# Kernel tuning notes

Measured on AMD Instinct MI355X. Metric: run time of the kernel, lower is better.

## Reference

```python
import jax, jax.numpy as jnp
from jax import lax
import numpy as np

D_MODEL = 1024
BATCH = 8
SEQ = 4096
DEPTH = 4

HEAD_DIM = 64
N_HEADS_GROUP = 4
GROUP_WIDTH = N_HEADS_GROUP * HEAD_DIM
N_MIXERS = 4
D_MIX = N_MIXERS * GROUP_WIDTH
D_PLE = 256

RWKV_DECAY_RANK = 32
RWKV_ICL_RANK = 32
RWKV_GATE_RANK = 64
RWKV_GN_EPS = 64e-5
RWKV_WIDTHS = (GROUP_WIDTH, GROUP_WIDTH, GROUP_WIDTH, RWKV_DECAY_RANK, RWKV_ICL_RANK, RWKV_GATE_RANK)
D_IN_A = 3 * GROUP_WIDTH + RWKV_DECAY_RANK + RWKV_ICL_RANK + RWKV_GATE_RANK

GLA_KEY_DIM = 32
GLA_QK_WIDTH = N_HEADS_GROUP * GLA_KEY_DIM
GLA_GATE_RANK = 16
GLA_TAU = 16.0
GLA_CHUNK = 64
GLA_WIDTHS = (GLA_QK_WIDTH, GLA_QK_WIDTH, GROUP_WIDTH, GLA_GATE_RANK, GROUP_WIDTH)
D_IN_B = 2 * GLA_QK_WIDTH + 2 * GROUP_WIDTH + GLA_GATE_RANK

MLSTM_CONV = 4
MLSTM_CHUNK = 64
MLSTM_WIDTHS = (GROUP_WIDTH, GROUP_WIDTH, GROUP_WIDTH, GROUP_WIDTH, N_HEADS_GROUP, N_HEADS_GROUP)
D_IN_C = 4 * GROUP_WIDTH + 2 * N_HEADS_GROUP

MLA_Q_RANK = 256
MLA_KV_RANK = 128
MLA_NOPE = 64
MLA_ROPE = 32
MLA_V = HEAD_DIM
MLA_WIDTHS = (MLA_Q_RANK, MLA_KV_RANK, MLA_ROPE)
D_IN_D = MLA_Q_RANK + MLA_KV_RANK + MLA_ROPE
ROPE_THETA = 10000.0
ATTN_BLOCK = 128

D_IN = D_IN_A + D_IN_B + D_IN_C + D_IN_D

N_EXPERT_GROUPS = 4
EXPERTS_PER_GROUP = 8
N_EXPERTS = N_EXPERT_GROUPS * EXPERTS_PER_GROUP
TOP_K = 2
D_EXPERT = 512
MOE_BLOCK = 256

DN_ALPHA = (2.0 * DEPTH) ** 0.25
DN_BETA = (8.0 * DEPTH) ** -0.25
LN_EPS = 1e-5
NORM_EPS = 1e-6


def split_last(t, widths):
    return jnp.split(t, np.cumsum(widths)[:-1].tolist(), axis=-1)


def heads(t, d):
    return t.reshape(t.shape[:-1] + (t.shape[-1] // d, d))


def layer_norm(x, g, b, eps):
    xf = x.astype(jnp.float32)
    xc = xf - jnp.mean(xf, axis=-1, keepdims=True)
    y = xc * lax.rsqrt(jnp.mean(xc * xc, axis=-1, keepdims=True) + eps) * g
    if b is not None:
        y = y + b
    return y.astype(x.dtype)


def rms_norm(x, g, eps):
    xf = x.astype(jnp.float32)
    return (xf * lax.rsqrt(jnp.mean(xf * xf, axis=-1, keepdims=True) + eps) * g).astype(x.dtype)


def token_shift(x):
    return jnp.pad(x, ((0, 0), (1, 0), (0, 0)))[:, :-1]


def causal_depthwise_conv(x, w, b):
    width, ch = w.shape
    y = lax.conv_general_dilated(x, w[:, None, :].astype(x.dtype), window_strides=(1,),
                                 padding=((width - 1, 0),), dimension_numbers=('NWC', 'WIO', 'NWC'),
                                 feature_group_count=ch)
    return y + b


def rope_cos_sin(positions):
    inv_freq = ROPE_THETA ** (-jnp.arange(0, MLA_ROPE, 2, dtype=jnp.float32) / MLA_ROPE)
    ang = positions.astype(jnp.float32)[..., None] * inv_freq
    return jnp.cos(ang), jnp.sin(ang)


def apply_rope(x, cos, sin):
    x1, x2 = jnp.split(x, 2, axis=-1)
    return jnp.concatenate([x1 * cos - x2 * sin, x1 * sin + x2 * cos], axis=-1).astype(x.dtype)


def rwkv7_scan(r, w, k, v, a, b):
    bsz, _, nh, n = r.shape

    def step(state, inp):
        r_t, w_t, k_t, v_t, a_t, b_t = inp
        sa = jnp.einsum('bhvk,bhk->bhv', state, a_t)
        state = state * w_t[:, :, None, :] + sa[..., None] * b_t[:, :, None, :] + v_t[..., None] * k_t[:, :, None, :]
        return state, jnp.einsum('bhvk,bhk->bhv', state, r_t)

    seq = tuple(jnp.moveaxis(t, 1, 0) for t in (r, w, k, v, a, b))
    _, y = lax.scan(step, jnp.zeros((bsz, nh, n, n), jnp.float32), seq)
    return jnp.moveaxis(y, 0, 1)


def rwkv7_group(u, mu, w0, w_up, a0, a_up, g_up, k_k, k_a, r_k, gn_g, gn_b):
    bsz, s, _ = u.shape
    u = u + (token_shift(u) - u) * mu
    r, k, v, wd, ad, gd = split_last(u, RWKV_WIDTHS)
    log_neg_logw = -jax.nn.softplus(-(w0 + jnp.tanh(wd) @ w_up)) - 0.5
    decay = jnp.exp(-jnp.exp(log_neg_logw.astype(jnp.float32)))
    a = jax.nn.sigmoid(a0 + ad @ a_up)
    g = jax.nn.sigmoid(gd) @ g_up
    kk = heads(k * k_k, HEAD_DIM).astype(jnp.float32)
    kk = kk / jnp.maximum(jnp.sqrt(jnp.sum(kk * kk, axis=-1, keepdims=True)), 1e-12)
    k = k * (1.0 + (a - 1.0) * k_a)
    rh, kh, vh, ah = (heads(t, HEAD_DIM).astype(jnp.float32) for t in (r, k, v, a))
    y = rwkv7_scan(rh, heads(decay, HEAD_DIM), kh, vh, -kk, kk * ah)
    y = layer_norm(y, gn_g.reshape(N_HEADS_GROUP, HEAD_DIM), gn_b.reshape(N_HEADS_GROUP, HEAD_DIM), RWKV_GN_EPS)
    y = y + jnp.sum(rh * kh * r_k, axis=-1, keepdims=True) * vh
    return (y.reshape(bsz, s, GROUP_WIDTH) * g).astype(u.dtype)


def gla_chunked(q, k, v, log_a):
    bsz, s, nh, dk = q.shape
    dv = v.shape[-1]
    n = s // GLA_CHUNK

    def chunks(t):
        return jnp.moveaxis(t.astype(jnp.float32).reshape(bsz, n, GLA_CHUNK, nh, t.shape[-1]), 1, 0)

    causal = jnp.tril(jnp.ones((GLA_CHUNK, GLA_CHUNK), dtype=bool))[None, :, :, None, None]

    def step(state, inp):
        qc, kc, vc, lac = inp
        b = jnp.cumsum(lac, axis=1)
        rel = jnp.exp(jnp.where(causal, b[:, :, None] - b[:, None, :], -jnp.inf))
        scores = jnp.einsum('bihd,bjhd,bijhd->bhij', qc, kc, rel)
        o = jnp.einsum('bhij,bjhv->bihv', scores, vc) + jnp.einsum('bihd,bhdv->bihv', qc * jnp.exp(b), state)
        b_end = b[:, -1]
        state = state * jnp.exp(b_end)[..., None] + jnp.einsum('bjhd,bjhv->bhdv', kc * jnp.exp(b_end[:, None] - b), vc)
        return state, o

    _, o = lax.scan(step, jnp.zeros((bsz, nh, dk, dv), jnp.float32), (chunks(q), chunks(k), chunks(v), chunks(log_a)))
    return jnp.moveaxis(o, 0, 1).reshape(bsz, s, nh, dv)


def gla_group(u, alpha_up, alpha_b, norm_g):
    bsz, s, _ = u.shape
    q, k, v, ad, gate = split_last(u, GLA_WIDTHS)
    log_a = jax.nn.log_sigmoid((ad @ alpha_up + alpha_b).astype(jnp.float32)) / GLA_TAU
    o = gla_chunked(heads(q, GLA_KEY_DIM) * GLA_KEY_DIM ** -0.5, heads(k, GLA_KEY_DIM),
                    heads(v, HEAD_DIM), heads(log_a, GLA_KEY_DIM))
    o = rms_norm(o, norm_g.reshape(N_HEADS_GROUP, HEAD_DIM), NORM_EPS)
    return (o.reshape(bsz, s, GROUP_WIDTH) * jax.nn.silu(gate)).astype(u.dtype)


def mlstm_chunked(q, k, v, log_i, log_f):
    bsz, s, nh, d = q.shape
    c = MLSTM_CHUNK
    n = s // c

    def chunks(t):
        return jnp.moveaxis(t.reshape((bsz, n, c) + t.shape[2:]), 1, 0)

    causal = jnp.tril(jnp.ones((c, c), dtype=bool))

    def step(carry, inp):
        mem, nrm, m = carry
        qc, kc, vc, li, lf = inp
        li = jnp.swapaxes(li, 1, 2)
        f_cum = jnp.cumsum(jnp.swapaxes(lf, 1, 2), axis=-1)
        log_w = jnp.where(causal, f_cum[..., :, None] - f_cum[..., None, :] + li[..., None, :], -jnp.inf)
        log_carry = f_cum + m[..., None]
        m_row = jnp.maximum(jnp.max(log_w, axis=-1), log_carry)
        sc = jnp.einsum('bihd,bjhd->bhij', qc, kc) * jnp.exp(log_w - m_row[..., None])
        w_c = jnp.exp(log_carry - m_row)
        num = jnp.einsum('bhij,bjhd->bhid', sc, vc) + w_c[..., None] * jnp.einsum('bihd,bhde->bhie', qc, mem)
        den = jnp.sum(sc, axis=-1) + w_c * jnp.einsum('bihd,bhd->bhi', qc, nrm)
        h = num / jnp.maximum(jnp.abs(den), jnp.exp(-m_row))[..., None]
        f_end = f_cum[..., -1]
        log_kv = f_end[..., None] - f_cum + li
        m_new = jnp.maximum(f_end + m, jnp.max(log_kv, axis=-1))
        kw = jnp.exp(log_kv - m_new[..., None])
        carry_decay = jnp.exp(f_end + m - m_new)
        mem = carry_decay[..., None, None] * mem + jnp.einsum('bhj,bjhd,bjhe->bhde', kw, kc, vc)
        nrm = carry_decay[..., None] * nrm + jnp.einsum('bhj,bjhd->bhd', kw, kc)
        return (mem, nrm, m_new), jnp.swapaxes(h, 1, 2)

    init = (jnp.zeros((bsz, nh, d, d), jnp.float32), jnp.zeros((bsz, nh, d), jnp.float32),
            jnp.zeros((bsz, nh), jnp.float32))
    _, h = lax.scan(step, init, tuple(chunks(t) for t in (q, k, v, log_i, log_f)))
    return jnp.moveaxis(h, 0, 1).reshape(bsz, s, nh, d)


def mlstm_group(u, conv_w, conv_b, i_b, f_b, norm_g):
    bsz, s, _ = u.shape
    q, k, v, o, ig, fg = split_last(u, MLSTM_WIDTHS)
    qk = jax.nn.silu(causal_depthwise_conv(jnp.concatenate([q, k], axis=-1), conv_w, conv_b))
    q, k = jnp.split(qk, 2, axis=-1)
    log_i = (ig + i_b).astype(jnp.float32)
    log_f = jax.nn.log_sigmoid((fg + f_b).astype(jnp.float32))
    h = mlstm_chunked(heads(q, HEAD_DIM).astype(jnp.float32),
                      heads(k, HEAD_DIM).astype(jnp.float32) * HEAD_DIM ** -0.5,
                      heads(v, HEAD_DIM).astype(jnp.float32), log_i, log_f)
    h = layer_norm(h, norm_g.reshape(N_HEADS_GROUP, HEAD_DIM), None, LN_EPS)
    return (h.reshape(bsz, s, GROUP_WIDTH) * jax.nn.sigmoid(o)).astype(u.dtype)


def mla_group(u, cos, sin, q_norm_g, w_uq, kv_norm_g, w_ukv):
    bsz, s, _ = u.shape
    cq, ckv, kr = split_last(u, MLA_WIDTHS)
    q = heads(rms_norm(cq, q_norm_g, NORM_EPS) @ w_uq, MLA_NOPE + MLA_ROPE)
    kv = heads(rms_norm(ckv, kv_norm_g, NORM_EPS) @ w_ukv, MLA_NOPE + MLA_V)
    q_nope, q_rope = jnp.split(q, [MLA_NOPE], axis=-1)
    k_nope, v = jnp.split(kv, [MLA_NOPE], axis=-1)
# ... rest of the reference not shown
```

## Files before the change

### kernel.hip

```cpp
#ifndef CPU_TEST
#include <hip/hip_runtime.h>
#include <cstdio>
#include <cstdint>
#define HD __device__ __forceinline__
#define HDM __device__ __forceinline__
#define LANES 64
#else
#include <cmath>
#include <cstdio>
#include <cstdint>
#include <cstring>
#include <algorithm>
#define HD static inline
#define HDM inline
#define LANES 1
#endif

#define ONE_LAUNCH 1
#ifndef CFG_SMALL
constexpr int BATCH = 8, SEQ = 4096, DM = 1024, DEPTH = 4, DPLE = 256, DEXP = 512;
#else
constexpr int BATCH = 2, SEQ = 256, DM = 128, DEPTH = 2, DPLE = 32, DEXP = 128;
#endif
constexpr int T = BATCH * SEQ;
constexpr int DMIX = 1024, GW = 256, HD64 = 64, NH = 4;
constexpr int DIN = 3128, DINP = 3328;
constexpr int UA = 0, UA_R = 0, UA_K = 256, UA_V = 512, UA_WD = 768, UA_AD = 800, UA_GD = 832, DINA = 896;
constexpr int UB = 896, UB_Q = 896, UB_K = 1024, UB_V = 1152, UB_AD = 1408, UB_G = 1424;
constexpr int UC = 1680, UC_Q = 1680, UC_K = 1936, UC_V = 2192, UC_O = 2448, UC_IG = 2704, UC_FG = 2708;
constexpr int UD = 2712, UD_CQ = 2712, UD_CKV = 2968, UD_KR = 3096;
constexpr int NEXP = 32, NGRP = 4, EPG = 8;
constexpr int MAXROWS = 2 * T + NEXP * 256;
constexpr float DN_ALPHA = 1.681792830507429f;
constexpr float LN_EPS = 1e-5f, NORM_EPS = 1e-6f, RWKV_GN_EPS = 64e-5f;
static_assert(DEPTH == 4 || DEPTH == 2, "alpha below assumes depth");
HD float dn_alpha() { return DEPTH == 4 ? 1.681792830507429f : 1.4142135623730951f; }

enum { I_X = 0, I_P, I_POS, I_WIN, I_MU, I_W0, I_WUP, I_A0, I_AUP, I_GUP, I_KK, I_KA, I_RK, I_GNG, I_GNB, I_GLA_UP, I_GLA_B, I_GLA_G,
       I_CONVW, I_CONVB, I_IB, I_FB, I_MLN_G, I_QNG, I_WUQ, I_KVNG, I_WUKV, I_WOUT, I_LN1G, I_LN1B, I_WRG, I_BRG, I_WRE, I_BRE,
       I_WG, I_WU, I_WD, I_PLEG, I_PLEBG, I_PLEW, I_LN2G, I_LN2B, N_IN };

typedef unsigned short bf16_t;
HD float bf2f(bf16_t h) { unsigned u = (unsigned)h << 16; return __builtin_bit_cast(float, u); }
HD bf16_t f2bf(float f) { unsigned u = __builtin_bit_cast(unsigned, f); return (bf16_t)((u + 0x7fffu + ((u >> 16) & 1u)) >> 16); }
HD unsigned pk2(float lo, float hi) { return (unsigned)f2bf(lo) | ((unsigned)f2bf(hi) << 16); }
typedef float f4v __attribute__((vector_size(16)));
typedef unsigned u4v __attribute__((vector_size(16)));
HD void ld8bf(const bf16_t* p, float* o) { const u4v w = *(const u4v*)p;
    for (int j = 0; j < 4; ++j) { o[2 * j] = __builtin_bit_cast(float, w[j] << 16); o[2 * j + 1] = __builtin_bit_cast(float, w[j] & 0xffff0000u); } }
HD void st8bf(bf16_t* p, const float* a) { u4v w; for (int j = 0; j < 4; ++j) w[j] = pk2(a[2 * j], a[2 * j + 1]); *(u4v*)p = w; }

constexpr size_t MiB = (size_t)1 << 20;
constexpr size_t al256(size_t x) { return (x + 255) & ~(size_t)255; }
constexpr size_t WS_CTL = 0, CTL_BYTES = 1 * MiB;
constexpr size_t WS_WIN = WS_CTL + CTL_BYTES;
constexpr size_t WS_WOUT = WS_WIN + al256((size_t)DINP * DM * 2);
constexpr size_t WS_WPG = WS_WOUT + al256((size_t)DM * DMIX * 2);
constexpr size_t WS_WP = WS_WPG + al256((size_t)DM * DM * 2);
constexpr size_t WS_WGU = WS_WP + al256((size_t)DM * DPLE * 2);
constexpr size_t WS_WD = WS_WGU + al256((size_t)NEXP * 2 * DEXP * DM * 2);
constexpr size_t WS_X = WS_WD + al256((size_t)NEXP * DM * DEXP * 2);
constexpr size_t WS_XB = WS_X + al256((size_t)T * DM * 4);
constexpr size_t WS_U = WS_XB + al256((size_t)T * DM * 2);
constexpr size_t WS_MIX = WS_U + al256((size_t)T * DINP * 2);
constexpr size_t WS_PB = WS_MIX + al256((size_t)T * DMIX * 2);
constexpr size_t WS_WUQ = WS_PB + al256((size_t)T * DPLE * 2);
constexpr size_t WS_WUKV = WS_WUQ + al256((size_t)512 * 256 * 2);
constexpr size_t WS_ROPE = WS_WUKV + al256((size_t)512 * 256 * 2);
constexpr size_t WS_RSTD = WS_ROPE + al256((size_t)T * 32 * 4);
constexpr size_t WS_SCR = WS_RSTD + al256((size_t)T * 2 * 4);
constexpr size_t TV = al256((size_t)T * GW * 4);
constexpr size_t WS_RW_R = WS_SCR, WS_RW_W = WS_RW_R + TV, WS_RW_K = WS_RW_W + TV, WS_RW_V = WS_RW_K + TV, WS_RW_A = WS_RW_V + TV,
                 WS_RW_B = WS_RW_A + TV, WS_RW_G = WS_RW_B + TV;
constexpr size_t WS_RW_PL = WS_RW_R, WS_RW_RY = WS_RW_R + (size_t)16 * MiB;
constexpr size_t WS_RW_QG = WS_RW_W, WS_RW_Y0 = WS_RW_K, WS_RW_GC = WS_RW_V;
static_assert(TV >= (size_t)32 * MiB || T < 32768, "chunk buffers alias the f32 field region");
constexpr size_t WS_YA = WS_RW_G + TV, WS_YB = WS_YA + TV, WS_YC = WS_YB + TV;
constexpr size_t WS_DEN = WS_YC + TV;
constexpr size_t WS_QK = WS_DEN + al256((size_t)T * 4 * 4);
constexpr size_t WS_GA = WS_QK + al256((size_t)T * 512 * 4);
constexpr size_t WS_LG = WS_GA + al256((size_t)T * 128 * 4);
constexpr size_t WS_AQ = WS_LG + al256((size_t)T * 8 * 4);
constexpr size_t WS_AK = WS_AQ + al256((size_t)T * 384 * 2);
constexpr size_t WS_AV = WS_AK + al256((size_t)T * 384 * 2);
constexpr size_t WS_RW_GG = WS_AV + al256((size_t)T * 256 * 2);
constexpr size_t WS_RW_VS = WS_RW_GG + al256((size_t)T * 256 * 2);
constexpr size_t WS_RW_BON = WS_RW_VS + al256((size_t)T * 256 * 2);
constexpr size_t WS_GLA_BLOB = WS_QK;
constexpr size_t WS_ML_BLOB = WS_RW_A;
constexpr size_t WS_MIXER_END = WS_RW_BON + al256((size_t)T * 4 * 4);
constexpr size_t WS_XG = WS_SCR;
constexpr size_t WS_H = WS_XG + al256((size_t)MAXROWS * DM * 2);
constexpr size_t WS_YBUF = WS_H + al256((size_t)MAXROWS * DEXP * 2);
constexpr size_t WS_PP = WS_YBUF + al256((size_t)2 * T * DM * 2);
constexpr size_t WS_TOKINFO = WS_PP + al256((size_t)T * DM * 2);
constexpr size_t WS_LIST = WS_TOKINFO + al256((size_t)T * 16);
constexpr size_t WS_ROWINFO = WS_LIST + al256((size_t)NEXP * T * 4);
constexpr size_t WS_ROWGATE = WS_ROWINFO + al256((size_t)MAXROWS * 4);
constexpr size_t WS_MOE_END = WS_ROWGATE + al256((size_t)MAXROWS * 4);
constexpr size_t WS_END = WS_MIXER_END > WS_MOE_END ? WS_MIXER_END : WS_MOE_END;
constexpr int CW_BAR = 4096;
constexpr int CW_ATT = 8192;
constexpr int CW_CNT = 16384;

struct Ctx {
    const void* in[N_IN];
    float* out;
    unsigned char* ws;
};
#ifndef CPU_TEST
typedef const __attribute__((address_space(4))) Ctx& CtxRef;
#else
typedef CtxRef CtxRef;
#endif
#define INF(i) ((const float*)C.in[i])
#define WSP(T_, off) ((T_*)(C.ws + (off)))

#ifndef CPU_TEST
HD float dpp_f(float v, int sel) { const int x = __builtin_bit_cast(int, v); int y;
    if (sel == 0) y = __builtin_amdgcn_update_dpp(0, x, 0xB1, 0xF, 0xF, true);
    else if (sel == 1) y = __builtin_amdgcn_update_dpp(0, x, 0x4E, 0xF, 0xF, true);
    else if (sel == 2) y = __builtin_amdgcn_update_dpp(0, x, 0x141, 0xF, 0xF, true);
    else y = __builtin_amdgcn_update_dpp(0, x, 0x140, 0xF, 0xF, true);
    return __builtin_bit_cast(float, y); }
HD float wave_sum(float v) {
    v += dpp_f(v, 0); v += dpp_f(v, 1); v += dpp_f(v, 2); v += dpp_f(v, 3);
    const int x = __builtin_bit_cast(int, v);
    return (__builtin_bit_cast(float, __builtin_amdgcn_readlane(x, 0)) + __builtin_bit_cast(float, __builtin_amdgcn_readlane(x, 16))) +
           (__builtin_bit_cast(float, __builtin_amdgcn_readlane(x, 32)) + __builtin_bit_cast(float, __builtin_amdgcn_readlane(x, 48))); }
HD float wave_max(float v) {
    v = fmaxf(v, dpp_f(v, 0)); v = fmaxf(v, dpp_f(v, 1)); v = fmaxf(v, dpp_f(v, 2)); v = fmaxf(v, dpp_f(v, 3));
    const int x = __builtin_bit_cast(int, v);
    return fmaxf(fmaxf(__builtin_bit_cast(float, __builtin_amdgcn_readlane(x, 0)), __builtin_bit_cast(float, __builtin_amdgcn_readlane(x, 16))),
                 fmaxf(__builtin_bit_cast(float, __builtin_amdgcn_readlane(x, 32)), __builtin_bit_cast(float, __builtin_amdgcn_readlane(x, 48)))); }
HD unsigned atom_add(unsigned* p, unsigned v) { return atomicAdd(p, v); }
#define WSYNC() __builtin_amdgcn_wave_barrier(); asm volatile("s_waitcnt lgkmcnt(0)" ::: "memory")
typedef __attribute__((address_space(3))) float* wsh_t;
#else
HD float wave_sum(float v) { return v; }
HD float wave_max(float v) { return v; }
HD unsigned atom_add(unsigned* p, unsigned v) { unsigned o = *p; *p += v; return o; }
#define WSYNC()
typedef float* wsh_t;
#endif
HD float sigmoidf_(float x) { return 1.f / (1.f + expf(-x)); }
#ifndef CPU_TEST
HD float softplusf_(float x) { return x > 15.f ? x : __logf(1.f + __expf(x)); }
#else
HD float softplusf_(float x) { return x > 20.f ? x : (x < -20.f ? expf(x) : log1pf(expf(x))); }
#endif
HD float siluf_(float x) { return x * sigmoidf_(x); }

HD int rowmap(int mode, int n) { return mode == 0 ? n : (mode == 1 ? (n >> 7) * 256 + (n & 127) : (n >> 7) * 256 + 128 + (n & 127)); }
HD void transpose_item(const float* W, int K, int N, int ldw, bf16_t* WT, int ldk, int mode, int item, int lane, wsh_t scr) {
    const int nblk = (N + 31) / 32, kb = item / nblk, nb = item % nblk, k0 = 64 * kb, n0 = 32 * nb;
    for (int idx = lane; idx < 2048; idx += LANES) { const int kk = idx >> 5, nn = idx & 31; const int n = n0 + nn;
        scr[kk * 33 + nn] = (n < N) ? W[(size_t)(k0 + kk) * ldw + n] : 0.f; }
    WSYNC();
    for (int idx = lane; idx < 256; idx += LANES) { const int n = idx >> 3, c = idx & 7;
        unsigned o[4];
        for (int j = 0; j < 4; ++j) o[j] = pk2(scr[(8 * c + 2 * j) * 33 + n], scr[(8 * c + 2 * j + 1) * 33 + n]);
        unsigned* dst = (unsigned*)(WT + (size_t)rowmap(mode, n0 + n) * ldk + k0 + 8 * c);
        dst[0] = o[0]; dst[1] = o[1]; dst[2] = o[2]; dst[3] = o[3]; }
    WSYNC();
}
HD void stage_convert(CtxRef C, int l, int gw, int ngw, int lane, wsh_t scr) {
    constexpr int NB_IN = DINP / 32;
    constexpr int I_IN = (DM / 64) * NB_IN, I_OUT = (DMIX / 64) * (DM / 32), I_PG = (DM / 64) * (DM / 32), I_PW = (DPLE / 64 > 0 ? DPLE / 64 : 1) * (DM / 32);
    constexpr int I_G1 = (DM / 64) * (DEXP / 32), I_D1 = (DEXP / 64) * (DM / 32);
    constexpr int NIT = I_IN + I_OUT + I_PG + I_PW + NEXP * (2 * I_G1 + I_D1);
    static_assert(DPLE % 32 == 0 && DEXP % 64 == 0, "shapes");
    for (int it = gw; it < NIT; it += ngw) {
        int r = it;
        if (r < I_IN) {
            const int nblk = NB_IN, kb = r / nblk, nb = r % nblk, k0 = 64 * kb, n0 = 32 * nb;
            const float* W = INF(I_WIN) + (size_t)l * DM * DIN; bf16_t* WT = WSP(bf16_t, WS_WIN);
            for (int idx = lane; idx < 2048; idx += LANES) { const int kk = idx >> 5, nn = idx & 31; const int n = n0 + nn;
                scr[kk * 33 + nn] = (n < DIN) ? W[(size_t)(k0 + kk) * DIN + n] : 0.f; }
            WSYNC();
            for (int idx = lane; idx < 256; idx += LANES) { const int n = idx >> 3, c = idx & 7; unsigned o[4];
                for (int j = 0; j < 4; ++j) o[j] = pk2(scr[(8 * c + 2 * j) * 33 + n], scr[(8 * c + 2 * j + 1) * 33 + n]);
                unsigned* dst = (unsigned*)(WT + (size_t)(n0 + n) * DM + k0 + 8 * c); dst[0] = o[0]; dst[1] = o[1]; dst[2] = o[2]; dst[3] = o[3]; }
            WSYNC();
            continue; }
        r -= I_IN;
        if (r < I_OUT) { transpose_item(INF(I_WOUT) + (size_t)l * DMIX * DM, DMIX, DM, DM, WSP(bf16_t, WS_WOUT), DMIX, 0, r, lane, scr); continue; } r -= I_OUT;
        if (r < I_PG) { transpose_item(INF(I_PLEG) + (size_t)l * DM * DM, DM, DM, DM, WSP(bf16_t, WS_WPG), DM, 0, r, lane, scr); continue; } r -= I_PG;
        if (r < I_PW) {
            if (DPLE >= 64) transpose_item(INF(I_PLEW) + (size_t)l * DPLE * DM, DPLE, DM, DM, WSP(bf16_t, WS_WP), DPLE, 0, r, lane, scr);
            continue; } r -= I_PW;
        const int e = r / (2 * I_G1 + I_D1); r -= e * (2 * I_G1 + I_D1);
        if (r < I_G1) { transpose_item(INF(I_WG) + ((size_t)l * NEXP + e) * DM * DEXP, DM, DEXP, DEXP, WSP(bf16_t, WS_WGU) + (size_t)e * 2 * DEXP * DM, DM, 1, r, lane, scr); continue; } r -= I_G1;
        if (r < I_G1) { transpose_item(INF(I_WU) + ((size_t)l * NEXP + e) * DM * DEXP, DM, DEXP, DEXP, WSP(bf16_t, WS_WGU) + (size_t)e * 2 * DEXP * DM, DM, 2, r, lane, scr); continue; } r -= I_G1;
        transpose_item(INF(I_WD) + ((size_t)l * NEXP + e) * DEXP * DM, DEXP, DM, DM, WSP(bf16_t, WS_WD) + (size_t)e * DM * DEXP, DEXP, 0, r, lane, scr);
    }
    {   const float* wq = INF(I_WUQ) + (size_t)l * 256 * 384; const float* gq = INF(I_QNG) + l * 256; bf16_t* o = WSP(bf16_t, WS_WUQ);
        for (int i = gw * LANES + lane; i < 512 * 256; i += ngw * LANES) { const int n = i >> 8, k = i & 255; o[i] = f2bf(n < 384 ? gq[k] * wq[(size_t)k * 384 + n] : 0.f); }
        const float* wk = INF(I_WUKV) + (size_t)l * 128 * 512; const float* gk = INF(I_KVNG) + l * 128; bf16_t* o2 = WSP(bf16_t, WS_WUKV);
// ... 567 lines not shown
}
__device__ __forceinline__ void ln1_router_coop(CtxRef C, int l, __attribute__((address_space(3))) unsigned char* lds) {
    int tid = threadIdx.x; asm volatile("" : "+v"(tid));
    const int lane = tid & 63, w = __builtin_amdgcn_readfirstlane(tid >> 6);
    float* X1 = C.out; bf16_t* xb = WSP(bf16_t, WS_XB);
    const float* g = INF(I_LN1G) + l * DM; const float* b = INF(I_LN1B) + l * DM;
    const float* wrg = INF(I_WRG) + (size_t)l * DM * NGRP; const float* brg = INF(I_BRG) + l * NGRP;
    const float* wre = INF(I_WRE) + (size_t)l * DM * NEXP; const float* bre = INF(I_BRE) + l * NEXP;
    unsigned* cnt = WSP(unsigned, WS_CTL) + CW_CNT + l * NEXP * 64;
    int* tokinfo = WSP(int, WS_TOKINFO); int* list = WSP(int, WS_LIST);
    __attribute__((address_space(3))) float* part = (__attribute__((address_space(3))) float*)lds;
    for (int tb0 = blockIdx.x * 128; tb0 < T; tb0 += gridDim.x * 128) {
        for (int i = 0; i < 16; i += 2) { const int t = tb0 + w * 16 + i;
            ln_rows_v<2>(X1 + (size_t)t * DM, g, b, X1 + (size_t)t * DM, xb + (size_t)t * DM, lane); }
        asm volatile("s_waitcnt vmcnt(0)" ::: "memory");
        __syncthreads();
        for (int half = 0; half < 2; ++half) {
            const int t = tb0 + half * 64 + lane;
            float acc[36];
#pragma unroll
            for (int j = 0; j < 36; ++j) acc[j] = 0.f;
            const float* xr = X1 + (size_t)t * DM + 128 * w;
#pragma unroll 1
            for (int k4 = 0; k4 < 32; ++k4) {
                const f4v x = *(const f4v*)(xr + 4 * k4);
#pragma unroll
                for (int kk = 0; kk < 4; ++kk) { const int k = 128 * w + 4 * k4 + kk;
                    typedef __attribute__((address_space(4))) const float cfl; cfl* we = (cfl*)(wre + (size_t)k * NEXP); cfl* wg = (cfl*)(wrg + (size_t)k * NGRP);
#pragma unroll
                    for (int j = 0; j < 4; ++j) acc[j] += x[kk] * wg[j];
#pragma unroll
                    for (int j = 0; j < 32; ++j) acc[4 + j] += x[kk] * we[j]; } }
#pragma unroll
            for (int j = 0; j < 36; ++j) part[(w * 36 + j) * 64 + lane] = acc[j];
            __syncthreads();
            if (w == 0) {
                float lg[NGRP], le[NEXP];
#pragma unroll
                for (int j = 0; j < NGRP; ++j) { float s = brg[j];
#pragma unroll
                    for (int ww = 0; ww < 8; ++ww) s += part[(ww * 36 + j) * 64 + lane]; lg[j] = s; }
#pragma unroll
                for (int j = 0; j < NEXP; ++j) { float s = bre[j];
#pragma unroll
                    for (int ww = 0; ww < 8; ++ww) s += part[(ww * 36 + 4 + j) * 64 + lane]; le[j] = s; }
                int gi = 0; float gm = lg[0];
#pragma unroll
                for (int j = 1; j < NGRP; ++j) if (lg[j] > gm) { gm = lg[j]; gi = j; }
                float gs = 0.f;
#pragma unroll
                for (int j = 0; j < NGRP; ++j) gs += expf(lg[j] - gm);
                const float group_p = 1.f / gs;
                float el[EPG];
#pragma unroll
                for (int j = 0; j < EPG; ++j) { float v = le[j];
#pragma unroll
                    for (int g2 = 1; g2 < NGRP; ++g2) v = (gi == g2) ? le[g2 * EPG + j] : v;
                    el[j] = v; }
                int e0 = 0; float m0 = el[0];
#pragma unroll
                for (int j = 1; j < EPG; ++j) if (el[j] > m0) { m0 = el[j]; e0 = j; }
                int e1 = -1; float m1 = -3.0e38f;
#pragma unroll
                for (int j = 0; j < EPG; ++j) if (j != e0 && el[j] > m1) { m1 = el[j]; e1 = j; }
                const float p1 = expf(m1 - m0); const float g0 = group_p / (1.f + p1), g1 = group_p * p1 / (1.f + p1);
                const int E0 = gi * EPG + e0, E1 = gi * EPG + e1;
                tokinfo[(size_t)t * 4 + 0] = E0; tokinfo[(size_t)t * 4 + 1] = E1;
                ((float*)tokinfo)[(size_t)t * 4 + 2] = g0; ((float*)tokinfo)[(size_t)t * 4 + 3] = g1;
                const unsigned s0 = atomicAdd(cnt + E0 * 64, 1u); list[(size_t)E0 * T + s0] = t * 2 + 0;
                const unsigned s1 = atomicAdd(cnt + E1 * 64, 1u); list[(size_t)E1 * T + s1] = t * 2 + 1;
            }
            __syncthreads();
        }
    }
}
#endif

#ifndef CPU_TEST
namespace pg8 {
#define PG8_LAS __attribute__((address_space(3)))
typedef short bf16x8 __attribute__((ext_vector_type(8)));
typedef float f32x4 __attribute__((ext_vector_type(4)));
constexpr int BM = 256, BK = 64, HALF = 128, HTB = HALF * BK * 2, STAGE_BYTES = 8 * HTB;
__device__ __forceinline__ int lds_byte(int r, int c) { const int st = (r >> 4) * 2 + (c >> 5), rr = r & 15, cc = c & 31, ob = rr * 64 + cc * 2; return st * 1024 + (ob ^ (((ob >> 9) & 1) << 5)); }
__device__ __forceinline__ void stage_rc(int b, int& R, int& C) { const int st = b / 1024, sb = b % 1024, swz = sb ^ (((sb >> 9) & 1) << 5); R = (st >> 1) * 16 + swz / 64; C = (st & 1) * 32 + (swz % 64) / 2; }
__device__ __forceinline__ int perm32(int rho) { const int n = rho >> 4, i = rho & 15; return 8 * (i >> 2) + 4 * n + (i & 3); }
struct Unit { int pm, pn; long aoff, boff; };
struct Gemm { const bf16_t* A; const bf16_t* Bt; int lda, ldb, K; };

template <class F> __device__ __forceinline__ void run_epi(const F& f, const f32x4 (&acc)[2][2][4][2], const Unit& u, int wr, int wc, int fr, int fq) {
#pragma unroll
    for (int ai = 0; ai < 2; ++ai)
#pragma unroll
        for (int m = 0; m < 4; ++m) { const int row = u.pm * BM + ai * HALF + wr * 64 + m * 16 + fr;
            if constexpr (F::MODE == 1) { const int hcol = u.pn * 128 + wc * 32 + 8 * fq; float g[8], up[8];
#pragma unroll
                for (int j = 0; j < 4; ++j) { g[j] = acc[ai][0][m][0][j]; g[4 + j] = acc[ai][0][m][1][j]; up[j] = acc[ai][1][m][0][j]; up[4 + j] = acc[ai][1][m][1][j]; }
                f.put8gu(row, hcol, g, up); }
            else if constexpr (F::PERM) {
#pragma unroll
                for (int bj = 0; bj < 2; ++bj) { const int col = u.pn * BM + bj * HALF + wc * 32 + 8 * fq; float a[8];
#pragma unroll
                    for (int j = 0; j < 4; ++j) { a[j] = acc[ai][bj][m][0][j]; a[4 + j] = acc[ai][bj][m][1][j]; }
                    f.put8(row, col, a); } }
            else {
#pragma unroll
                for (int bj = 0; bj < 2; ++bj)
#pragma unroll
                    for (int n = 0; n < 2; ++n) { const int col = u.pn * BM + bj * HALF + wc * 32 + 16 * n + 4 * fq; float a[4];
#pragma unroll
                        for (int j = 0; j < 4; ++j) a[j] = acc[ai][bj][m][n][j];
                        f.put4(row, col, a); } }
        }
}

template <class Epi, class Sched>
__device__ __forceinline__ void gemm_phase(PG8_LAS unsigned char* lds, const Gemm g, const Sched& S, const Epi& E) {
    int tid = threadIdx.x; asm volatile("" : "+v"(tid));
    const int wid = __builtin_amdgcn_readfirstlane(tid >> 6), lane = tid & 63, wr = wid >> 2, wc = wid & 3, fr = lane & 15, fq = lane >> 4;
    const int K = g.K, nt = K / BK;
    unsigned voffA[2], voffB[2];
#pragma unroll
    for (int i = 0; i < 2; ++i) { int R, C; stage_rc(tid * 16 + i * 8192, R, C); const int Rb = Epi::PERM ? ((R & ~31) + perm32(R & 31)) : R;
        voffA[i] = (unsigned)(R * g.lda + C) * 2u; voffB[i] = (unsigned)(Rb * g.ldb + C) * 2u; }
    const size_t kstep = (size_t)(BK * 2);
    const size_t hstepA = (size_t)HALF * g.lda * 2, hstepB = (size_t)HALF * g.ldb * 2;
    const unsigned ldsw = (unsigned)wid * 1024u;
    const int aoff = lds_byte(wr * 64 + fr, fq * 8), boff = lds_byte(wc * 32 + fr, fq * 8);
#define PG8_SA(b, h) (((b) * 2 + (h)) * HTB)
#define PG8_SB(b, h) ((4 + (b) * 2 + (h)) * HTB)
#define PG8_STAGE(bufoff, gbase, voff) do { _Pragma("unroll") for (int _i = 0; _i < 2; ++_i) \
        __builtin_amdgcn_global_load_lds((const unsigned*)((const char*)(gbase) + (voff)[_i]), (PG8_LAS unsigned*)(lds + (bufoff) + ldsw + _i * 8192), 16, 0, 0); } while (0)
#define PG8_LDA(dst, b, h) do { _Pragma("unroll") for (int m = 0; m < 4; ++m) _Pragma("unroll") for (int k = 0; k < 2; ++k) dst[m][k] = *(const PG8_LAS bf16x8*)(lds + PG8_SA(b, h) + aoff + m * 2048 + k * 1024); } while (0)
#define PG8_LDB(dst, b, h) do { _Pragma("unroll") for (int n = 0; n < 2; ++n) _Pragma("unroll") for (int k = 0; k < 2; ++k) dst[n][k] = *(const PG8_LAS bf16x8*)(lds + PG8_SB(b, h) + boff + n * 2048 + k * 1024); } while (0)
#define PG8_MMA(ai, bj, At, Bt) do { __builtin_amdgcn_s_setprio(1); _Pragma("unroll") for (int m = 0; m < 4; ++m) _Pragma("unroll") for (int n = 0; n < 2; ++n) _Pragma("unroll") for (int k = 0; k < 2; ++k) \
        acc[ai][bj][m][n] = __builtin_amdgcn_mfma_f32_16x16x32_bf16(Bt[n][k], At[m][k], acc[ai][bj][m][n], 0, 0, 0); __builtin_amdgcn_s_setprio(0); } while (0)
#define PG8_WAIT_V(n) asm volatile("s_waitcnt vmcnt(" #n ")" ::: "memory")
#define PG8_WAIT_L(n) asm volatile("s_waitcnt lgkmcnt(" #n ")" ::: "memory")
#define PG8_BAR __builtin_amdgcn_s_barrier()
#define PG8_SCHED __builtin_amdgcn_sched_barrier(0)
    Unit cur, nxt; int ui = 0;
    if (!S.next(0, cur)) return;
    f32x4 acc[2][2][4][2];
#pragma unroll
    for (int a = 0; a < 2; ++a)
#pragma unroll
        for (int b = 0; b < 2; ++b)
#pragma unroll
            for (int m = 0; m < 4; ++m)
#pragma unroll
                for (int n = 0; n < 2; ++n) acc[a][b][m][n] = (f32x4){0.f, 0.f, 0.f, 0.f};
    bf16x8 At[4][2], B0[2][2], B1[2][2];
    const char* cA = (const char*)g.A + cur.aoff; const char* cB = (const char*)g.Bt + cur.boff;
    PG8_STAGE(PG8_SB(0, 0), cB, voffB); PG8_STAGE(PG8_SA(0, 0), cA, voffA); PG8_STAGE(PG8_SB(0, 1), cB + hstepB, voffB); PG8_STAGE(PG8_SA(0, 1), cA + hstepA, voffA);
    if (wr == 1) PG8_BAR;
    PG8_WAIT_V(4); PG8_BAR;
    PG8_STAGE(PG8_SB(1, 0), cB + kstep, voffB); PG8_STAGE(PG8_SA(1, 0), cA + kstep, voffA); PG8_STAGE(PG8_SB(1, 1), cB + hstepB + kstep, voffB);
    PG8_WAIT_V(6); PG8_BAR;
    for (;;) {
        const bool has_next = S.next(ui + 1, nxt);
        const char* nA = has_next ? (const char*)g.A + nxt.aoff : cA; const char* nB = has_next ? (const char*)g.Bt + nxt.boff : cB;
_Pragma("unroll 1")
        for (int t = 0; t < nt; t += 2) {
            const bool last = (t == nt - 2);
            const char* a1 = cA + (size_t)(t + 1) * kstep;
            const char* a2 = last ? nA : cA + (size_t)(t + 2) * kstep; const char* b2 = last ? nB : cB + (size_t)(t + 2) * kstep;
            const char* a3 = a2 + kstep; const char* b3 = b2 + kstep;
            PG8_LDB(B0, 0, 0); PG8_SCHED; PG8_LDA(At, 0, 0); PG8_STAGE(PG8_SA(1, 1), a1 + hstepA, voffA);
            PG8_WAIT_L(8); PG8_BAR; PG8_WAIT_L(0); PG8_MMA(0, 0, At, B0); PG8_BAR; PG8_SCHED;
            PG8_LDB(B1, 0, 1); PG8_STAGE(PG8_SB(0, 0), b2, voffB);
            PG8_BAR; PG8_WAIT_L(0); PG8_MMA(0, 1, At, B1); PG8_BAR;
            PG8_LDA(At, 0, 1); PG8_STAGE(PG8_SA(0, 0), a2, voffA);
            PG8_BAR; PG8_WAIT_L(0); PG8_MMA(1, 0, At, B0); PG8_BAR; PG8_SCHED;
            PG8_STAGE(PG8_SB(0, 1), b2 + hstepB, voffB);
            PG8_WAIT_V(6); PG8_BAR; PG8_MMA(1, 1, At, B1); PG8_BAR;
            PG8_LDB(B0, 1, 0); PG8_SCHED; PG8_LDA(At, 1, 0); PG8_STAGE(PG8_SA(0, 1), a2 + hstepA, voffA);
            PG8_WAIT_L(8); PG8_BAR; PG8_WAIT_L(0); PG8_MMA(0, 0, At, B0); PG8_BAR; PG8_SCHED;
            PG8_LDB(B1, 1, 1); PG8_STAGE(PG8_SB(1, 0), b3, voffB);
            PG8_BAR; PG8_WAIT_L(0); PG8_MMA(0, 1, At, B1); PG8_BAR;
            PG8_LDA(At, 1, 1); PG8_STAGE(PG8_SA(1, 0), a3, voffA);
            PG8_BAR; PG8_WAIT_L(0); PG8_MMA(1, 0, At, B0); PG8_BAR; PG8_SCHED;
            PG8_STAGE(PG8_SB(1, 1), b3 + hstepB, voffB);
            PG8_WAIT_V(6); PG8_BAR; PG8_MMA(1, 1, At, B1); PG8_BAR;
        }
        run_epi(E, acc, cur, wr, wc, fr, fq);
        if (!has_next) break;
#pragma unroll
        for (int a = 0; a < 2; ++a)
#pragma unroll
            for (int b = 0; b < 2; ++b)
#pragma unroll
                for (int m = 0; m < 4; ++m)
#pragma unroll
                    for (int n = 0; n < 2; ++n) acc[a][b][m][n] = (f32x4){0.f, 0.f, 0.f, 0.f};
        cur = nxt; cA = nA; cB = nB; ++ui;
    }
    PG8_WAIT_V(0);
    if (wr == 0) PG8_BAR;
    PG8_BAR;
#undef PG8_SA
#undef PG8_SB
#undef PG8_STAGE
#undef PG8_LDA
#undef PG8_LDB
#undef PG8_MMA
#undef PG8_WAIT_V
#undef PG8_WAIT_L
#undef PG8_BAR
#undef PG8_SCHED
}
struct DenseOrder {
    int nM, nN, G, c; long astep, bstep;
    __device__ __forceinline__ bool next(int i, Unit& u) const {
        const long L = (long)i * G + c; if (L >= (long)nM * nN) return false;
        const int w = (int)L; const int nig = 8 * nN, gid = w / nig, fm = gid * 8, gsz = (nM - fm) < 8 ? (nM - fm) : 8;
        u.pm = fm + ((w % nig) % gsz); u.pn = (w % nig) / gsz; u.aoff = (long)u.pm * astep; u.boff = (long)u.pn * bstep; return true; }
};
struct MoeOrder {
    const PG8_LAS int* tbl; int nM, nN, G, c; long astep, bstep, estep;
    __device__ __forceinline__ bool next(int i, Unit& u) const {
        const long L = (long)i * G + c; if (L >= (long)nM * nN) return false;
        const int w = (int)L; u.pm = w / nN; u.pn = w % nN; const int e = tbl[u.pm];
        u.aoff = (long)u.pm * astep; u.boff = (long)e * estep + (long)u.pn * bstep; return true; }
};
}
#endif

#ifndef CPU_TEST
namespace att {
typedef short bf16x8 __attribute__((ext_vector_type(8)));
typedef short s16x4 __attribute__((ext_vector_type(4)));
typedef float f32x16 __attribute__((ext_vector_type(16)));
typedef float f32x2_t __attribute__((ext_vector_type(2))); typedef __bf16 bf16x2_t __attribute__((ext_vector_type(2)));
typedef unsigned u32x4 __attribute__((ext_vector_type(4)));
typedef unsigned u32x2 __attribute__((ext_vector_type(2)));
#define ATT_LAS __attribute__((address_space(3)))
#define BAR_LDS() asm volatile("s_waitcnt lgkmcnt(0)\n\ts_barrier" ::: "memory")
constexpr int KP = 104, VP = 68;
constexpr int KBUF = 64 * KP * 2, VBUF = 64 * VP * 2;
constexpr int LDS_NEED = 2 * KBUF + 2 * VBUF;
__device__ __forceinline__ unsigned cvtpk(float lo, float hi) { f32x2_t v = {lo, hi}; bf16x2_t b = __builtin_convertvector(v, bf16x2_t); return __builtin_bit_cast(unsigned, b); }
__device__ __forceinline__ int crow(int r, int hi) { return (r & 3) + 8 * (r >> 2) + 4 * hi; }
__device__ __forceinline__ u32x4 scale8(const u32x4& w, float s) { u32x4 o;
#pragma unroll
    for (int j = 0; j < 4; ++j) o[j] = cvtpk(__builtin_bit_cast(float, w[j] << 16) * s, __builtin_bit_cast(float, w[j] & 0xffff0000u) * s);
    return o; }
__device__ __forceinline__ void unit(ATT_LAS unsigned char* lds, const bf16_t* Q, const bf16_t* K, const bf16_t* V, const float* rstd, bf16_t* mix, int b, int h, int qb) {
    int tid = threadIdx.x; asm volatile("" : "+v"(tid));
    const int lane = tid & 63, w = __builtin_amdgcn_readfirstlane(tid >> 6), r32 = lane & 31, hi = lane >> 5;
    const size_t tb = (size_t)b * SEQ;
    const int q = qb * 256 + w * 32 + r32;
    bf16x8 qr[6];
    { const bf16_t* qrow = Q + (tb + q) * 384 + h * 96 + 8 * hi;
      const float rq = rstd[(tb + q) * 2];
#pragma unroll
      for (int ks = 0; ks < 6; ++ks) qr[ks] = __builtin_bit_cast(bf16x8, scale8(*(const u32x4*)(qrow + 16 * ks), rq)); }
    f32x16 o0, o1;
#pragma unroll
    for (int r = 0; r < 16; ++r) { o0[r] = 0.f; o1[r] = 0.f; }
    float m = -1e30f, lsum = 0.f;
    const int NT = 4 * (qb + 1);
    const int kr0 = tid / 12, kp0 = tid % 12, kr1 = (tid + 512) / 12, kp1 = (tid + 512) % 12; const bool has1 = tid < 256;
    const int vk = tid >> 3, vp = tid & 7;
    const bf16_t* gK0 = K + (tb + kr0) * 384 + h * 96 + kp0 * 8; const bf16_t* gK1 = K + (tb + kr1) * 384 + h * 96 + kp1 * 8;
    const bf16_t* gV = V + (tb + vk) * 256 + h * 64 + vp * 8;
    u32x4 sk0, sk1, sv; sk1 = (u32x4){0u, 0u, 0u, 0u};
    const float* gR0 = rstd + (tb + kr0) * 2 + 1; const float* gR1 = rstd + (tb + kr1) * 2 + 1; const float* gRv = rstd + (tb + vk) * 2 + 1;
    float s0 = gR0[0], s1 = has1 ? gR1[0] : 0.f, s2 = gRv[0];
    sk0 = *(const u32x4*)gK0; if (has1) sk1 = *(const u32x4*)gK1; sv = *(const u32x4*)gV;
#define ATT_WRITE(buf) do { \
        if (kp0 < 8) sk0 = scale8(sk0, s0); if (kp1 < 8) sk1 = scale8(sk1, s1); sv = scale8(sv, s2); \
        *(ATT_LAS u32x4*)(lds + (buf) * KBUF + (kr0 * KP + kp0 * 8) * 2) = sk0; \
        if (has1) *(ATT_LAS u32x4*)(lds + (buf) * KBUF + (kr1 * KP + kp1 * 8) * 2) = sk1; \
        ATT_LAS unsigned short* vt_ = (ATT_LAS unsigned short*)(lds + 2 * KBUF + (buf) * VBUF); \
        _Pragma("unroll") for (int j = 0; j < 4; ++j) { vt_[(8 * vp + 2 * j) * VP + vk] = (unsigned short)(sv[j] & 0xffffu); vt_[(8 * vp + 2 * j + 1) * VP + vk] = (unsigned short)(sv[j] >> 16); } } while (0)
    ATT_WRITE(0);
    BAR_LDS();
    for (int t = 0; t < NT; ++t) {
        const int buf = t & 1;
        if (t + 1 < NT) { const size_t adv = (size_t)(t + 1) * 64; sk0 = *(const u32x4*)(gK0 + adv * 384); if (has1) sk1 = *(const u32x4*)(gK1 + adv * 384); sv = *(const u32x4*)(gV + adv * 256);
            s0 = gR0[adv * 2]; if (has1) s1 = gR1[adv * 2]; s2 = gRv[adv * 2]; }
        f32x16 p0, p1;
#pragma unroll
        for (int r = 0; r < 16; ++r) { p0[r] = 0.f; p1[r] = 0.f; }
        { ATT_LAS const unsigned char* kb = lds + buf * KBUF + (r32 * KP + 8 * hi) * 2;
#pragma unroll
          for (int ks = 0; ks < 6; ++ks) { const bf16x8 a0 = *(ATT_LAS const bf16x8*)(kb + ks * 32), a1 = *(ATT_LAS const bf16x8*)(kb + 32 * KP * 2 + ks * 32);
              p0 = __builtin_amdgcn_mfma_f32_32x32x16_bf16(a0, qr[ks], p0, 0, 0, 0); p1 = __builtin_amdgcn_mfma_f32_32x32x16_bf16(a1, qr[ks], p1, 0, 0, 0); } }
        if (t >= NT - 4) {
            const int k0 = t * 64;
#pragma unroll
            for (int r = 0; r < 16; ++r) { const int kk = k0 + crow(r, hi); if (kk > q) p0[r] = -1e30f; if (kk + 32 > q) p1[r] = -1e30f; } }
        float rm = p0[0];
#pragma unroll
        for (int r = 1; r < 16; ++r) rm = fmaxf(rm, p0[r]);
#pragma unroll
        for (int r = 0; r < 16; ++r) rm = fmaxf(rm, p1[r]);
        rm = fmaxf(rm, __shfl_xor(rm, 32));
        const float mn = fmaxf(m, rm); const float alpha = __builtin_amdgcn_exp2f(m - mn); m = mn;
        float ps = 0.f;
#pragma unroll
        for (int r = 0; r < 16; ++r) { p0[r] = __builtin_amdgcn_exp2f(p0[r] - mn); p1[r] = __builtin_amdgcn_exp2f(p1[r] - mn); ps += p0[r] + p1[r]; }
        lsum = lsum * alpha + ps;
#pragma unroll
        for (int r = 0; r < 16; ++r) { o0[r] *= alpha; o1[r] *= alpha; }
        { ATT_LAS const unsigned char* vb = lds + 2 * KBUF + buf * VBUF + (r32 * VP + 4 * hi) * 2;
#pragma unroll
          for (int s = 0; s < 4; ++s) {
              u32x4 pw;
              if (s == 0) pw = (u32x4){cvtpk(p0[0], p0[1]), cvtpk(p0[2], p0[3]), cvtpk(p0[4], p0[5]), cvtpk(p0[6], p0[7])};
              else if (s == 1) pw = (u32x4){cvtpk(p0[8], p0[9]), cvtpk(p0[10], p0[11]), cvtpk(p0[12], p0[13]), cvtpk(p0[14], p0[15])};
              else if (s == 2) pw = (u32x4){cvtpk(p1[0], p1[1]), cvtpk(p1[2], p1[3]), cvtpk(p1[4], p1[5]), cvtpk(p1[6], p1[7])};
              else pw = (u32x4){cvtpk(p1[8], p1[9]), cvtpk(p1[10], p1[11]), cvtpk(p1[12], p1[13]), cvtpk(p1[14], p1[15])};
              const bf16x8 pb = __builtin_bit_cast(bf16x8, pw);
              const u32x2 a00 = *(ATT_LAS const u32x2*)(vb + s * 32), a01 = *(ATT_LAS const u32x2*)(vb + s * 32 + 16);
              const u32x2 a10 = *(ATT_LAS const u32x2*)(vb + 32 * VP * 2 + s * 32), a11 = *(ATT_LAS const u32x2*)(vb + 32 * VP * 2 + s * 32 + 16);
              const bf16x8 va0 = __builtin_bit_cast(bf16x8, (u32x4){a00[0], a00[1], a01[0], a01[1]}), va1 = __builtin_bit_cast(bf16x8, (u32x4){a10[0], a10[1], a11[0], a11[1]});
              o0 = __builtin_amdgcn_mfma_f32_32x32x16_bf16(va0, pb, o0, 0, 0, 0); o1 = __builtin_amdgcn_mfma_f32_32x32x16_bf16(va1, pb, o1, 0, 0, 0); } }
        if (t + 1 < NT) ATT_WRITE(buf ^ 1);
        BAR_LDS();
    }
#undef ATT_WRITE
    lsum += __shfl_xor(lsum, 32);
    const float inv = 1.f / lsum;
    bf16_t* orow = mix + (tb + q) * DMIX + 768 + h * 64;
#pragma unroll
    for (int rg = 0; rg < 4; ++rg) {
        u32x2 w0 = {cvtpk(o0[4 * rg] * inv, o0[4 * rg + 1] * inv), cvtpk(o0[4 * rg + 2] * inv, o0[4 * rg + 3] * inv)};
        u32x2 w1 = {cvtpk(o1[4 * rg] * inv, o1[4 * rg + 1] * inv), cvtpk(o1[4 * rg + 2] * inv, o1[4 * rg + 3] * inv)};
        *(u32x2*)(orow + 8 * rg + 4 * hi) = w0; *(u32x2*)(orow + 32 + 8 * rg + 4 * hi) = w1; }
}
}
#endif

#ifndef CPU_TEST
namespace lin {
using att::bf16x8; using att::f32x16; using att::u32x4; using att::u32x2; using att::cvtpk; using att::crow;
constexpr int PT = 68;
template <int DK, int NDV> struct Lay {
    static constexpr int PQ = DK + 8;
    static constexpr int OFF_Q = 0, OFF_K = OFF_Q + 64 * PQ * 2, OFF_KH = OFF_K + 64 * PQ * 2, OFF_VT = OFF_KH + DK * PT * 2, OFF_DEC = OFF_VT + NDV * PT * 2, BUF = OFF_DEC + 256;
};
__device__ __forceinline__ bf16x8 ldA16(ATT_LAS const unsigned char* p) { return *(ATT_LAS const bf16x8*)p; }
__device__ __forceinline__ bf16x8 ldP8(ATT_LAS const unsigned char* p) { const u32x2 a = *(ATT_LAS const u32x2*)p, b = *(ATT_LAS const u32x2*)(p + 16); return __builtin_bit_cast(bf16x8, (u32x4){a[0], a[1], b[0], b[1]}); }
__device__ __forceinline__ bf16x8 pack8(const f32x16& x, int s) {
    u32x4 p;
    if (s == 0) p = (u32x4){cvtpk(x[0], x[1]), cvtpk(x[2], x[3]), cvtpk(x[4], x[5]), cvtpk(x[6], x[7])};
    else p = (u32x4){cvtpk(x[8], x[9]), cvtpk(x[10], x[11]), cvtpk(x[12], x[13]), cvtpk(x[14], x[15])};
    return __builtin_bit_cast(bf16x8, p); }
#define MF32(a, b, c) __builtin_amdgcn_mfma_f32_32x32x16_bf16((a), (b), (c), 0, 0, 0)
template <int DK, int NDV> __device__ __forceinline__ void compute(ATT_LAS const unsigned char* B, int ib, int dvb, int r32, int hi, f32x16 (&H)[DK / 32], f32x16& O) {
// ... 717 lines not shown
```

Baseline: 8.053 ms.

## Restructure GEMM main loop into four phases and use hardware bf16 packing

```diff
diff --git a/kernel.hip b/kernel.hip
--- a/kernel.hip
+++ b/kernel.hip
@@ -43,7 +43,12 @@
 typedef unsigned short bf16_t;
 HD float bf2f(bf16_t h) { unsigned u = (unsigned)h << 16; return __builtin_bit_cast(float, u); }
 HD bf16_t f2bf(float f) { unsigned u = __builtin_bit_cast(unsigned, f); return (bf16_t)((u + 0x7fffu + ((u >> 16) & 1u)) >> 16); }
+#ifndef CPU_TEST
+HD unsigned pk2(float lo, float hi) { typedef float f2_t __attribute__((ext_vector_type(2))); typedef __bf16 b2_t __attribute__((ext_vector_type(2)));
+    f2_t v = {lo, hi}; b2_t b = __builtin_convertvector(v, b2_t); return __builtin_bit_cast(unsigned, b); }
+#else
 HD unsigned pk2(float lo, float hi) { return (unsigned)f2bf(lo) | ((unsigned)f2bf(hi) << 16); }
+#endif
 typedef float f4v __attribute__((vector_size(16)));
 typedef unsigned u4v __attribute__((vector_size(16)));
 HD void ld8bf(const bf16_t* p, float* o) { const u4v w = *(const u4v*)p;
@@ -917,9 +922,9 @@
                 for (int n = 0; n < 2; ++n) acc[a][b][m][n] = (f32x4){0.f, 0.f, 0.f, 0.f};
     bf16x8 At[4][2], B0[2][2], B1[2][2];
     const char* cA = (const char*)g.A + cur.aoff; const char* cB = (const char*)g.Bt + cur.boff;
-    PG8_STAGE(PG8_SB(0, 0), cB, voffB); PG8_STAGE(PG8_SA(0, 0), cA, voffA); PG8_STAGE(PG8_SB(0, 1), cB + hstepB, voffB); PG8_STAGE(PG8_SA(0, 1), cA + hstepA, voffA);
+    PG8_STAGE(PG8_SB(0, 0), cB, voffB); PG8_STAGE(PG8_SB(0, 1), cB + hstepB, voffB); PG8_STAGE(PG8_SA(0, 0), cA, voffA); PG8_STAGE(PG8_SA(0, 1), cA + hstepA, voffA);
     if (wr == 1) PG8_BAR;
-    PG8_WAIT_V(4); PG8_BAR;
+    PG8_WAIT_V(2); PG8_BAR;
     PG8_STAGE(PG8_SB(1, 0), cB + kstep, voffB); PG8_STAGE(PG8_SA(1, 0), cA + kstep, voffA); PG8_STAGE(PG8_SB(1, 1), cB + hstepB + kstep, voffB);
     PG8_WAIT_V(6); PG8_BAR;
     for (;;) {
@@ -931,23 +936,16 @@
             const char* a1 = cA + (size_t)(t + 1) * kstep;
             const char* a2 = last ? nA : cA + (size_t)(t + 2) * kstep; const char* b2 = last ? nB : cB + (size_t)(t + 2) * kstep;
             const char* a3 = a2 + kstep; const char* b3 = b2 + kstep;
-            PG8_LDB(B0, 0, 0); PG8_SCHED; PG8_LDA(At, 0, 0); PG8_STAGE(PG8_SA(1, 1), a1 + hstepA, voffA);
-            PG8_WAIT_L(8); PG8_BAR; PG8_WAIT_L(0); PG8_MMA(0, 0, At, B0); PG8_BAR; PG8_SCHED;
-            PG8_LDB(B1, 0, 1); PG8_STAGE(PG8_SB(0, 0), b2, voffB);
-            PG8_BAR; PG8_WAIT_L(0); PG8_MMA(0, 1, At, B1); PG8_BAR;
-            PG8_LDA(At, 0, 1); PG8_STAGE(PG8_SA(0, 0), a2, voffA);
-            PG8_BAR; PG8_WAIT_L(0); PG8_MMA(1, 0, At, B0); PG8_BAR; PG8_SCHED;
-            PG8_STAGE(PG8_SB(0, 1), b2 + hstepB, voffB);
-            PG8_WAIT_V(6); PG8_BAR; PG8_MMA(1, 1, At, B1); PG8_BAR;
-            PG8_LDB(B0, 1, 0); PG8_SCHED; PG8_LDA(At, 1, 0); PG8_STAGE(PG8_SA(0, 1), a2 + hstepA, voffA);
-            PG8_WAIT_L(8); PG8_BAR; PG8_WAIT_L(0); PG8_MMA(0, 0, At, B0); PG8_BAR; PG8_SCHED;
-            PG8_LDB(B1, 1, 1); PG8_STAGE(PG8_SB(1, 0), b3, voffB);
-            PG8_BAR; PG8_WAIT_L(0); PG8_MMA(0, 1, At, B1); PG8_BAR;
-            PG8_LDA(At, 1, 1); PG8_STAGE(PG8_SA(1, 0), a3, voffA);
-            PG8_BAR; PG8_WAIT_L(0); PG8_MMA(1, 0, At, B0); PG8_BAR; PG8_SCHED;
-            PG8_STAGE(PG8_SB(1, 1), b3 + hstepB, voffB);
-            PG8_WAIT_V(6); PG8_BAR; PG8_MMA(1, 1, At, B1); PG8_BAR;
+            PG8_LDB(B0, 0, 0); PG8_LDB(B1, 0, 1); PG8_SCHED; PG8_LDA(At, 0, 0); PG8_STAGE(PG8_SA(1, 1), a1 + hstepA, voffA);
+            PG8_WAIT_V(8); PG8_WAIT_L(0); PG8_BAR; PG8_MMA(0, 0, At, B0); PG8_MMA(0, 1, At, B1); PG8_BAR; PG8_SCHED;
+            PG8_LDA(At, 0, 1); PG8_STAGE(PG8_SB(0, 0), b2, voffB); PG8_STAGE(PG8_SB(0, 1), b2 + hstepB, voffB); PG8_STAGE(PG8_SA(0, 0), a2, voffA);
+            PG8_WAIT_V(8); PG8_WAIT_L(0); PG8_BAR; PG8_MMA(1, 0, At, B0); PG8_MMA(1, 1, At, B1); PG8_BAR; PG8_SCHED;
+            PG8_LDB(B0, 1, 0); PG8_LDB(B1, 1, 1); PG8_SCHED; PG8_LDA(At, 1, 0); PG8_STAGE(PG8_SA(0, 1), a2 + hstepA, voffA);
+            PG8_WAIT_V(8); PG8_WAIT_L(0); PG8_BAR; PG8_MMA(0, 0, At, B0); PG8_MMA(0, 1, At, B1); PG8_BAR; PG8_SCHED;
+            PG8_LDA(At, 1, 1); PG8_STAGE(PG8_SB(1, 0), b3, voffB); PG8_STAGE(PG8_SB(1, 1), b3 + hstepB, voffB); PG8_STAGE(PG8_SA(1, 0), a3, voffA);
+            PG8_WAIT_V(8); PG8_WAIT_L(0); PG8_BAR; PG8_MMA(1, 0, At, B0); PG8_MMA(1, 1, At, B1); PG8_BAR; PG8_SCHED;
         }
+        if (wr == 0) PG8_BAR;
         run_epi(E, acc, cur, wr, wc, fr, fq);
         if (!has_next) break;
 #pragma unroll
@@ -959,9 +957,9 @@
 #pragma unroll
                     for (int n = 0; n < 2; ++n) acc[a][b][m][n] = (f32x4){0.f, 0.f, 0.f, 0.f};
         cur = nxt; cA = nA; cB = nB; ++ui;
+        if (wr == 1) PG8_BAR;
     }
     PG8_WAIT_V(0);
-    if (wr == 0) PG8_BAR;
     PG8_BAR;
 #undef PG8_SA
 #undef PG8_SB
```

Measured after the change: 7.837 ms. 1.03x faster.
